# Kernel optimization log

Measured on AMD Instinct MI355X. Metric: run time of the kernel, lower is better.

The kernel has to match this reference:

```python
import jax, jax.numpy as jnp
from jax import lax
import numpy as np

D_MODEL = 1024
BATCH = 2
SEQ = 8192
DEPTH = 2
DEC_BATCH = 32
DEC_SEQ = 64
PAST_LEN = 2048

CHUNK = 64
Q_BLOCK = 128
ROPE_THETA = 10000.0
RMS_EPS = 1e-6
NEG_INF = -1e30
N_HEADS_A = 8
HEAD_DIM_A = 64
N_KV_A = 2
N_IDX = 4
D_IDX = 64
TOPK_MAX = 256
N_HEADS_R = 8
HEAD_DIM_R = 64
D_DECAY_LORA = 64
D_A_LORA = 64
GN_EPS = 64e-5
N_HEADS_M = 4
HEAD_DIM_M = 128
N_MEM = 256
N_BRANCH = 3
D_A = N_HEADS_A * HEAD_DIM_A
D_KV_A = N_KV_A * HEAD_DIM_A
D_R = N_HEADS_R * HEAD_DIM_R
D_M = N_HEADS_M * HEAD_DIM_M
D_SHIFT = 3 * D_R + D_DECAY_LORA + D_A_LORA
IN_SIZES = (D_A, D_KV_A, D_KV_A, N_IDX * D_IDX, D_IDX, N_IDX, D_A, D_SHIFT, D_R, D_M, D_M, N_BRANCH * D_MODEL)
D_IN = 2 * D_A + 2 * D_KV_A + N_IDX * D_IDX + D_IDX + N_IDX + D_SHIFT + D_R + 2 * D_M + N_BRANCH * D_MODEL


def _rmsnorm(x, g):
    xf = x.astype(jnp.float32)
    y = xf * lax.rsqrt(jnp.mean(xf * xf, axis=-1, keepdims=True) + RMS_EPS)
    return (y * g.astype(jnp.float32)).astype(x.dtype)


def _rotary(x, pos):
    d = x.shape[-1]
    inv = ROPE_THETA ** (-jnp.arange(0, d, 2, dtype=jnp.float32) / d)
    ang = pos.astype(jnp.float32)[:, None] * inv[None, :]
    cos = jnp.cos(ang)[None, :, None, :]
    sin = jnp.sin(ang)[None, :, None, :]
    xf = x.astype(jnp.float32)
    x1, x2 = xf[..., : d // 2], xf[..., d // 2:]
    return jnp.concatenate([x1 * cos - x2 * sin, x1 * sin + x2 * cos], axis=-1).astype(x.dtype)


def _split_cols(p):
    offs = np.cumsum(np.array(IN_SIZES))[:-1].tolist()
    return jnp.split(p, offs, axis=-1)


def _dsa_block(q, qi, wi, qpos, k_all, v_all, ki_all, topk):
    B, Tb, H, dh = q.shape
    kpos = jnp.arange(k_all.shape[1])
    s = jnp.einsum('bthd,bsd->bths', qi, ki_all, preferred_element_type=jnp.float32) * (D_IDX ** -0.5)
    score = jnp.einsum('bth,bths->bts', wi.astype(jnp.float32), jax.nn.relu(s))
    admissible = (kpos[None, :] // CHUNK) <= (qpos[:, None] // CHUNK)
    score = jnp.where(admissible[None], score, NEG_INF)
    _, idx = lax.top_k(score, topk)
    valid = (idx // CHUNK) <= (qpos[None, :, None] // CHUNK)
    take = jax.vmap(lambda a, i: a[i])
    k_sel = take(k_all, idx)
    v_sel = take(v_all, idx)
    qg = q.reshape(B, Tb, N_KV_A, H // N_KV_A, dh)
    logits = jnp.einsum('btjgd,btnjd->btjgn', qg, k_sel, preferred_element_type=jnp.float32) * (dh ** -0.5)
    logits = jnp.where(valid[:, :, None, None, :], logits, NEG_INF)
    p = jax.nn.softmax(logits, axis=-1).astype(v_sel.dtype)
    o = jnp.einsum('btjgn,btnjd->btjgd', p, v_sel)
    return o.reshape(B, Tb, H, dh)


def _dsa(q, qi, wi, qpos, k_all, v_all, ki_all, topk):
    B, T = q.shape[:2]
    qb = Q_BLOCK if T % Q_BLOCK == 0 else T
    nb = T // qb

    def blk(a):
        return jnp.moveaxis(a.reshape((B, nb, qb) + a.shape[2:]), 1, 0)

    o = lax.map(lambda args: _dsa_block(*args, k_all, v_all, ki_all, topk),
                (blk(q), blk(qi), blk(wi), qpos.reshape(nb, qb)))
    return jnp.moveaxis(o, 0, 1).reshape(q.shape)


def _rwkv(shifted, state0, w0, w2, a0, a2, k_k, k_a, r_k, ln_w, ln_b):
    f32 = jnp.float32
    B, T, _ = shifted.shape
    r, k, v, wl, al = jnp.split(shifted, [D_R, 2 * D_R, 3 * D_R, 3 * D_R + D_DECAY_LORA], axis=-1)
    w = -jax.nn.softplus(-(w0 + jnp.tanh(wl) @ w2).astype(f32)) - 0.5
    decay = jnp.exp(-jnp.exp(w))
    a = jax.nn.sigmoid((a0 + al @ a2).astype(f32))
    heads = lambda t: t.astype(f32).reshape(B, T, N_HEADS_R, HEAD_DIM_R)
    kk = heads(k * k_k)
    kk = kk / jnp.maximum(jnp.sqrt(jnp.sum(kk * kk, axis=-1, keepdims=True)), 1e-12)
    k = k.astype(f32) * (1.0 + (a - 1.0) * k_a.astype(f32))
    r, k, v, a, decay = heads(r), heads(k), heads(v), heads(a), heads(decay)

    def step(S, inp):
        rt, wt, kt, vt, at, bt = inp
        sa = jnp.einsum('bhij,bhj->bhi', S, at)
        S = S * wt[:, :, None, :] + sa[..., None] * bt[:, :, None, :] + vt[..., None] * kt[:, :, None, :]
        return S, jnp.einsum('bhij,bhj->bhi', S, rt)

    tm = lambda t: jnp.moveaxis(t, 1, 0)
    S_T, y = lax.scan(step, state0.astype(f32), (tm(r), tm(decay), tm(k), tm(v), tm(-kk), tm(kk * a)))
    y = jnp.moveaxis(y, 0, 1)
    mu = jnp.mean(y, axis=-1, keepdims=True)
    var = jnp.mean(jnp.square(y - mu), axis=-1, keepdims=True)
    y = ((y - mu) * lax.rsqrt(var + GN_EPS)).reshape(B, T, D_R) * ln_w.astype(f32) + ln_b.astype(f32)
    bonus = jnp.sum(r * k * r_k.astype(f32), axis=-1, keepdims=True) * v
    y = y + bonus.reshape(B, T, D_R)
    return y.astype(shifted.dtype), S_T


def _mem_kv(mem, g, w_kv):
    B = mem.shape[0]
    mk, mv = jnp.split(_rmsnorm(mem, g) @ w_kv, 2, axis=-1)
    return (mk.reshape(B, N_MEM, N_HEADS_M, HEAD_DIM_M), mv.reshape(B, N_MEM, N_HEADS_M, HEAD_DIM_M))


def _mem_attn(q, mem_k, mem_v):
    logits = jnp.einsum('bthd,bmhd->bthm', q, mem_k, preferred_element_type=jnp.float32) * (HEAD_DIM_M ** -0.5)
    p = jax.nn.softmax(logits, axis=-1).astype(mem_v.dtype)
    return jnp.einsum('bthm,bmhd->bthd', p, mem_v)


def _layer(x, past_k, past_v, past_ki, wkv0, shift0, mem_k, mem_v,
           norm_g, w_in, mu_shift, w0, w2, a0, a2, k_k, k_a, r_k, ln_w, ln_b,
           w_br_a, w_br_r, w_br_m, w_out):
    B, T, _ = x.shape
    pos0 = past_k.shape[1]
    h = _rmsnorm(x, norm_g)
    q, k, v, qi, ki, wi, za, sh, zb, qm, zm, gates = _split_cols(h @ w_in)
    pos = pos0 + jnp.arange(T)
    q = _rotary(q.reshape(B, T, N_HEADS_A, HEAD_DIM_A), pos)
    k = _rotary(k.reshape(B, T, N_KV_A, HEAD_DIM_A), pos)
    v = v.reshape(B, T, N_KV_A, HEAD_DIM_A)
    qi = _rotary(qi.reshape(B, T, N_IDX, D_IDX), pos)
    ki = _rotary(ki.reshape(B, T, 1, D_IDX), pos)[:, :, 0]
    wi = wi * (N_IDX ** -0.5)
    k_all = jnp.concatenate([past_k.astype(k.dtype), k], axis=1)
    v_all = jnp.concatenate([past_v.astype(v.dtype), v], axis=1)
    ki_all = jnp.concatenate([past_ki.astype(ki.dtype), ki], axis=1)
    topk = min(TOPK_MAX, (pos0 + T) // 4)
    o_a = _dsa(q, qi, wi, pos, k_all, v_all, ki_all, topk).reshape(B, T, D_A) * jax.nn.silu(za)
    prev = jnp.concatenate([shift0.astype(sh.dtype), sh[:, :-1]], axis=1)
    shifted = sh + (prev - sh) * mu_shift
    y_r, wkv_T = _rwkv(shifted, wkv0, w0, w2, a0, a2, k_k, k_a, r_k, ln_w, ln_b)
    o_r = y_r * jax.nn.silu(zb)
    o_m = _mem_attn(qm.reshape(B, T, N_HEADS_M, HEAD_DIM_M), mem_k, mem_v).reshape(B, T, D_M) * jax.nn.silu(zm)
    g_a, g_r, g_m = jnp.split(jax.nn.sigmoid(gates), N_BRANCH, axis=-1)
    merged = g_a * (o_a @ w_br_a) + g_r * (o_r @ w_br_r) + g_m * (o_m @ w_br_m)
    x = x + merged @ w_out
    return x, k, v, ki, wkv_T, sh[:, -1:]


def setup_inputs(seed: int = 0) -> dict:
    key = jax.random.key(seed)
    ks = iter(jax.random.split(key, 48))
    f32 = jnp.float32
    nrm = lambda shape, scale=1.0: scale * jax.random.normal(next(ks), shape, f32)
    unif = lambda shape, lo, hi: jax.random.uniform(next(ks), shape, f32, lo, hi)
    return {
        'x_prompt': nrm((BATCH, SEQ, D_MODEL)),
        'x_sample': nrm((DEC_BATCH, DEC_SEQ, D_MODEL)),
        'mem_prompt': nrm((BATCH, N_MEM, D_MODEL)),
        'cache_k': nrm((DEPTH, DEC_BATCH, PAST_LEN, N_KV_A, HEAD_DIM_A)),
        'cache_v': nrm((DEPTH, DEC_BATCH, PAST_LEN, N_KV_A, HEAD_DIM_A)),
        'cache_kidx': nrm((DEPTH, DEC_BATCH, PAST_LEN, D_IDX)),
        'state_wkv': nrm((DEPTH, DEC_BATCH, N_HEADS_R, HEAD_DIM_R, HEAD_DIM_R), 0.5),
        'state_shift': nrm((DEPTH, DEC_BATCH, 1, D_SHIFT)),
        'cache_mem_k': nrm((DEPTH, DEC_BATCH, N_MEM, N_HEADS_M, HEAD_DIM_M)),
        'cache_mem_v': nrm((DEPTH, DEC_BATCH, N_MEM, N_HEADS_M, HEAD_DIM_M)),
        'norm_g': 1.0 + nrm((DEPTH, D_MODEL), 0.02),
        'w_in': nrm((DEPTH, D_MODEL, D_IN), D_MODEL ** -0.5),
        'mu_shift': unif((DEPTH, D_SHIFT), 0.0, 1.0),
        'w0': unif((DEPTH, D_R), -6.0, 1.0),
        'w2': nrm((DEPTH, D_DECAY_LORA, D_R), 0.5 * D_DECAY_LORA ** -0.5),
        'a0': nrm((DEPTH, D_R), 0.1),
        'a2': nrm((DEPTH, D_A_LORA, D_R), 0.5 * D_A_LORA ** -0.5),
        'k_k': 0.85 + nrm((DEPTH, D_R), 0.02),
        'k_a': 1.0 + nrm((DEPTH, D_R), 0.02),
        'r_k': nrm((DEPTH, N_HEADS_R, HEAD_DIM_R), 0.1),
        'ln_x_w': 1.0 + nrm((DEPTH, D_R), 0.02),
        'ln_x_b': nrm((DEPTH, D_R), 0.02),
        'mem_norm_g': 1.0 + nrm((DEPTH, D_MODEL), 0.02),
        'w_mem_kv': nrm((DEPTH, D_MODEL, 2 * D_M), D_MODEL ** -0.5),
        'w_br_a': nrm((DEPTH, D_A, D_MODEL), D_A ** -0.5),
        'w_br_r': nrm((DEPTH, D_R, D_MODEL), D_R ** -0.5),
        'w_br_m': nrm((DEPTH, D_M, D_MODEL), D_M ** -0.5),
        'w_out': nrm((DEPTH, D_MODEL, D_MODEL), D_MODEL ** -0.5),
        'final_norm_g': 1.0 + nrm((D_MODEL,), 0.02),
    }


def reference(x_prompt, x_sample, mem_prompt, cache_k, cache_v, cache_kidx, state_wkv, state_shift,
              cache_mem_k, cache_mem_v, norm_g, w_in, mu_shift, w0, w2, a0, a2, k_k, k_a, r_k,
              ln_x_w, ln_x_b, mem_norm_g, w_mem_kv, w_br_a, w_br_r, w_br_m, w_out, final_norm_g):
    B = x_prompt.shape[0]
    dt = x_prompt.dtype
    xp, xs = x_prompt, x_sample
    pk, pv, pki, pwkv, psh, pmk, pmv = [], [], [], [], [], [], []
    sk, sv, ski, swkv, ssh = [], [], [], [], []
    for l in range(DEPTH):
        lw = (norm_g[l], w_in[l], mu_shift[l], w0[l], w2[l], a0[l], a2[l], k_k[l], k_a[l], r_k[l],
              ln_x_w[l], ln_x_b[l], w_br_a[l], w_br_r[l], w_br_m[l], w_out[l])
        mk, mv = _mem_kv(mem_prompt, mem_norm_g[l], w_mem_kv[l])
        empty_kv = jnp.zeros((B, 0, N_KV_A, HEAD_DIM_A), dt)
        xp, k_n, v_n, ki_n, wkv_n, sh_n = _layer(
            xp, empty_kv, empty_kv, jnp.zeros((B, 0, D_IDX), dt),
            jnp.zeros((B, N_HEADS_R, HEAD_DIM_R, HEAD_DIM_R), jnp.float32),
            jnp.zeros((B, 1, D_SHIFT), dt), mk, mv, *lw)
        pk.append(k_n); pv.append(v_n); pki.append(ki_n); pwkv.append(wkv_n); psh.append(sh_n)
        pmk.append(mk); pmv.append(mv)
        xs, k_n, v_n, ki_n, wkv_n, sh_n = _layer(
            xs, cache_k[l], cache_v[l], cache_kidx[l], state_wkv[l], state_shift[l],
            cache_mem_k[l], cache_mem_v[l], *lw)
        sk.append(k_n); sv.append(v_n); ski.append(ki_n); swkv.append(wkv_n); ssh.append(sh_n)
    y_prompt = _rmsnorm(xp, final_norm_g)
# ... rest of the reference not shown
```

## Files before the change

kernel.hip:

```cpp
#include <hip/hip_runtime.h>
#include <hip/hip_cooperative_groups.h>
#include <stdint.h>
#include <stdio.h>
#include <string.h>
namespace cg = cooperative_groups;

#define DI __device__ __forceinline__
#define PROBE_SKIP 2
typedef unsigned short bf16_t;
typedef __attribute__((ext_vector_type(8))) short bf16x8;
typedef __attribute__((ext_vector_type(4))) float f32x4;
typedef __attribute__((ext_vector_type(2))) float f32x2;

constexpr int DM = 1024;
constexpr int TP = 16384;
constexpr int TOK = 18432;
constexpr int DIN = 7876;
constexpr int N1 = 3328;
constexpr int N2 = 4608;
constexpr int RS = 1792;
constexpr int DSH = 1664;
constexpr int SMEM = 73728;
constexpr int SLOT = SMEM - 16;
constexpr int NROWS = 16384 + 32 * 2112;

constexpr size_t O_Y = 0;
constexpr size_t O_KP = 18874368;
constexpr size_t O_VP = O_KP + 4194304;
constexpr size_t O_KIP = O_VP + 4194304;
constexpr size_t O_WKVP = O_KIP + 2097152;
constexpr size_t O_SHP = O_WKVP + 131072;
constexpr size_t O_MKP = O_SHP + 6656;
constexpr size_t O_MVP = O_MKP + 524288;
constexpr size_t O_KS = O_MVP + 524288;
constexpr size_t O_VS = O_KS + 524288;
constexpr size_t O_KIS = O_VS + 524288;
constexpr size_t O_WKVS = O_KIS + 262144;
constexpr size_t O_SHS = O_WKVS + 2097152;

struct Params {
  const float *x_prompt, *x_sample, *mem_prompt, *cache_k, *cache_v, *cache_kidx, *state_wkv, *state_shift,
      *cache_mem_k, *cache_mem_v, *norm_g, *w_in, *mu_shift, *w0, *w2, *a0, *a2, *k_k, *k_a, *r_k, *ln_w, *ln_b,
      *mem_norm_g, *w_mem_kv, *w_br_a, *w_br_r, *w_br_m, *w_out, *final_g;
  float* out;
  bf16_t *Wt1, *Wt2, *Wmem, *Wbr, *Wout, *cmvT, *pmvT, *memn, *hb, *qa, *qi, *qm, *o_r, *merged, *G, *KB, *VB, *KIB;
  float *rope, *wi, *R, *yscan, *bnd, *bonus;
  unsigned* ctr;
};

DI int otid() { int t = __builtin_amdgcn_workitem_id_x(); asm volatile("" : "+v"(t)); return t; }
typedef __bf16 bf16x2_t __attribute__((ext_vector_type(2)));
DI unsigned pack2(float a, float b) {
  const f32x2 v = {a, b};
  const bf16x2_t r = __builtin_convertvector(v, bf16x2_t);
  return __builtin_bit_cast(unsigned, r);
}
DI bf16_t f2bf(float f) { return (bf16_t)(pack2(f, f) & 0xFFFFu); }
DI float bf2f(bf16_t b) { return __uint_as_float(((unsigned)b) << 16); }
DI bf16x8 cvt8(const float* p) {
  float4 x = *(const float4*)p, y = *(const float4*)(p + 4);
  union { bf16x8 v; unsigned u[4]; } r;
  r.u[0] = pack2(x.x, x.y); r.u[1] = pack2(x.z, x.w); r.u[2] = pack2(y.x, y.y); r.u[3] = pack2(y.z, y.w);
  return r.v;
}
template <int CTRL> DI float dpp_add(float x) {
  int y = __builtin_amdgcn_update_dpp(0, __float_as_int(x), CTRL, 0xF, 0xF, false);
  return x + __int_as_float(y);
}
DI float rowsum16(float x) {
  x = dpp_add<0xB1>(x);
  x = dpp_add<0x4E>(x);
  x = dpp_add<0x141>(x);
  x = dpp_add<0x140>(x);
  return x;
}
DI float wave_sum(float v) {
  v = rowsum16(v);
  const float a = __int_as_float(__builtin_amdgcn_readlane(__float_as_int(v), 0));
  const float b = __int_as_float(__builtin_amdgcn_readlane(__float_as_int(v), 16));
  const float c = __int_as_float(__builtin_amdgcn_readlane(__float_as_int(v), 32));
  const float d = __int_as_float(__builtin_amdgcn_readlane(__float_as_int(v), 48));
  return (a + b) + (c + d);
}
typedef unsigned u32x2 __attribute__((ext_vector_type(2)));
DI float red4_sum(float x) {
  const u32x2 r = __builtin_amdgcn_permlane16_swap(__float_as_uint(x), __float_as_uint(x), false, false);
  const float s = __uint_as_float(r.x) + __uint_as_float(r.y);
  const u32x2 q = __builtin_amdgcn_permlane32_swap(__float_as_uint(s), __float_as_uint(s), false, false);
  return __uint_as_float(q.x) + __uint_as_float(q.y);
}
DI float red4_max(float x) {
  const u32x2 r = __builtin_amdgcn_permlane16_swap(__float_as_uint(x), __float_as_uint(x), false, false);
  const float s = fmaxf(__uint_as_float(r.x), __uint_as_float(r.y));
  const u32x2 q = __builtin_amdgcn_permlane32_swap(__float_as_uint(s), __float_as_uint(s), false, false);
  return fmaxf(__uint_as_float(q.x), __uint_as_float(q.y));
}
DI float sigmoidf_(float x) { return __builtin_amdgcn_rcpf(1.f + __expf(-x)); }
DI float siluf_(float x) { return x * __builtin_amdgcn_rcpf(1.f + __expf(-x)); }
DI f32x4 mfma16(bf16x8 a, bf16x8 b, f32x4 c) { return __builtin_amdgcn_mfma_f32_16x16x32_bf16(a, b, c, 0, 0, 0); }

DI const float* xrow_ptr(const Params& p, int l, int tok) {
  if (l == 0) return tok < TP ? p.x_prompt + (size_t)tok * DM : p.x_sample + (size_t)(tok - TP) * DM;
  return p.out + (size_t)tok * DM;
}


DI unsigned xcc_id() { return (unsigned)__builtin_amdgcn_s_getreg((3 << 11) | 20) & 0xFu; }
struct GBar { unsigned* w; unsigned xcc, mycen, nx, k; };
DI void gbar_init(GBar& g, unsigned* w) {
  g.w = w; g.xcc = (unsigned)__builtin_amdgcn_readfirstlane((int)xcc_id()); g.k = 0;
  unsigned nx = 0, mycen = 0;
  for (unsigned x = 0; x < 16; x++) {
    const unsigned c = __hip_atomic_load(&w[64 + 64 * x], __ATOMIC_RELAXED, __HIP_MEMORY_SCOPE_AGENT);
    if (c) nx++;
    if (x == g.xcc) mycen = c;
  }
  g.nx = (unsigned)__builtin_amdgcn_readfirstlane((int)nx);
  g.mycen = (unsigned)__builtin_amdgcn_readfirstlane((int)mycen);
}
DI void gbar(GBar& g) {
  g.k++;
  asm volatile("s_waitcnt vmcnt(0) lgkmcnt(0)" ::: "memory");
  __syncthreads();
  if (otid() == 0) {
    const unsigned a = __hip_atomic_fetch_add(&g.w[1152 + 64 * g.xcc], 1u, __ATOMIC_RELAXED, __HIP_MEMORY_SCOPE_AGENT) + 1u;
    if (a == g.k * g.mycen) {
      __builtin_amdgcn_fence(__ATOMIC_RELEASE, "agent");
      asm volatile("s_waitcnt vmcnt(0)" ::: "memory");
      __hip_atomic_fetch_add(&g.w[2240], 1u, __ATOMIC_RELAXED, __HIP_MEMORY_SCOPE_AGENT);
    }
    while (__hip_atomic_load(&g.w[2240], __ATOMIC_RELAXED, __HIP_MEMORY_SCOPE_AGENT) < g.k * g.nx) __builtin_amdgcn_s_sleep(1);
    __builtin_amdgcn_fence(__ATOMIC_ACQUIRE, "agent");
    asm volatile("s_waitcnt vmcnt(0)" ::: "memory");
  }
  __syncthreads();
}

DI int colmap(int kind, int n) {
  if (kind == 1) {
    if (n < 1092) return n;
    if (n < 1152) return -1;
    if (n < 2816) return 1604 + (n - 1152);
    return 3780 + (n - 2816);
  } else if (kind == 2) {
    if (n < 512) return 1092 + n;
    if (n < 1024) return 3268 + (n - 512);
    if (n < 1536) return 4292 + (n - 1024);
    return 4804 + (n - 1536);
  }
  return n;
}
DI void transpose_tile(const float* __restrict__ src, int ldsrc, int kind, int k0, int n0, bf16_t* __restrict__ dst,
                       int lddst, float* tile) {
  const int tid = otid();
  float v[16];
#pragma unroll
  for (int r = 0; r < 16; r++) {
    const int kk = r * 4 + (tid >> 6), nn = tid & 63;
    const int sc = colmap(kind, n0 + nn);
    v[r] = sc >= 0 ? src[(size_t)(k0 + kk) * ldsrc + sc] : 0.f;
  }
  __syncthreads();
#pragma unroll
  for (int r = 0; r < 16; r++) tile[(r * 4 + (tid >> 6)) * 65 + (tid & 63)] = v[r];
  __syncthreads();
#pragma unroll
  for (int r = 0; r < 8; r++) {
    const int nn = r * 8 + (tid >> 5), kk = (tid & 31) * 2;
    *(unsigned*)(dst + (size_t)(n0 + nn) * lddst + k0 + kk) = pack2(tile[kk * 65 + nn], tile[(kk + 1) * 65 + nn]);
  }
}
DI void norm_row_bf16(const float* __restrict__ x, const float* __restrict__ g, bf16_t* __restrict__ dst) {
  const int lane = otid() & 63;
  float4 v[4];
  float ss = 0.f;
#pragma unroll
  for (int i = 0; i < 4; i++) {
    v[i] = *(const float4*)(x + i * 256 + lane * 4);
    ss += v[i].x * v[i].x + v[i].y * v[i].y + v[i].z * v[i].z + v[i].w * v[i].w;
// ... 573 lines not shown
      float vn = v;
      if (s < 15) {
        w4n = *(const f32x4*)(bb + (s + 1) * 64 + jq * 4);
        r4n = *(const f32x4*)(bb + 1024 + (s + 1) * 64 + jq * 4);
        k4n = *(const f32x4*)(bb + 2048 + (s + 1) * 64 + jq * 4);
        a4n = *(const f32x4*)(bb + 3072 + (s + 1) * 64 + jq * 4);
        b4n = *(const f32x4*)(bb + 4096 + (s + 1) * 64 + jq * 4);
        vn = vb[(s + 1) * 16 + wave * 4 + g4];
      }
      __builtin_amdgcn_sched_barrier(0);
      const f32x2 vv = {v, v};
      const f32x2 t = Sa * a4.lo + Sb * a4.hi;
      const f32x2 na = Sa * w4.lo + vv * k4.lo;
      const f32x2 nb = Sb * w4.hi + vv * k4.hi;
      const float sa = rowsum16(t.x + t.y);
      const f32x2 sv = {sa, sa};
      Sa = na + sv * b4.lo;
      Sb = nb + sv * b4.hi;
      const f32x2 yy = Sa * r4.lo + Sb * r4.hi;
      const float y = rowsum16(yy.x + yy.y);
      ykeep = (jq == s) ? y : ykeep;
      w4 = w4n; r4 = r4n; k4 = k4n; a4 = a4n; b4 = b4n; v = vn;
    }
    if (!dry) *yo = ykeep;
    if (more) sstore((c + 1) & 1);
    __syncthreads();
  }
  float* so = isP ? p.out + O_WKVP + ((size_t)((l * 2 + b) * 8 + h) * 64 + i) * 64 + jq * 4
                  : p.out + O_WKVS + ((size_t)((l * 32 + b) * 8 + h) * 64 + i) * 64 + jq * 4;
  if (!dry) *(float4*)so = make_float4(Sa.x, Sa.y, Sb.x, Sb.y);
  __builtin_amdgcn_s_setprio(0);
}

DI void mem_task(const Params& p, int l, int tok0, char* smem, const bool dry) {
  bf16_t* st = (bf16_t*)smem;
  const int tid = otid(), lane = tid & 63, wave = tid >> 6;
  const int g4 = lane >> 4, cl = lane & 15;
  const TokInfo ti = tokinfo(tok0);
  const float* Kb = ti.isP ? p.out + O_MKP + (size_t)(l * 2 + ti.b) * 256 * 512
                           : p.cache_mem_k + (size_t)(l * 32 + ti.b) * 256 * 512;
  const bf16_t* Vb = ti.isP ? p.pmvT + (size_t)(l * 2 + ti.b) * 4 * 128 * 256
                            : p.cmvT + (size_t)(l * 32 + ti.b) * 4 * 128 * 256;
  const int q0 = tok0 + wave * 16;
  for (int h = 0; h < 4; h++) {
    bf16x8 qf[4];
#pragma unroll
    for (int ks = 0; ks < 4; ks++) qf[ks] = *(const bf16x8*)(p.qm + (size_t)(q0 + cl) * 512 + h * 128 + ks * 32 + g4 * 8);
    __syncthreads();
    {
      const float* kp = Kb + (size_t)(tid >> 5) * 512 + h * 128 + (tid & 31) * 4;
      bf16_t* sp = st + (tid >> 5) * 136 + (tid & 31) * 4;
#pragma unroll 1
      for (int hb2 = 0; hb2 < 4; hb2++) {
        float4 kv[8];
#pragma unroll
        for (int u = 0; u < 8; u++) kv[u] = *(const float4*)(kp + (size_t)u * 8 * 512);
#pragma unroll
        for (int u = 0; u < 8; u++) {
          uint2 w;
          w.x = pack2(kv[u].x, kv[u].y);
          w.y = pack2(kv[u].z, kv[u].w);
          *(uint2*)(sp + u * 8 * 136) = w;
        }
        kp += 64 * 512;
        sp += 64 * 136;
      }
    }
    __syncthreads();
    f32x4 S[16];
#pragma unroll
    for (int mt = 0; mt < 16; mt++) {
      f32x4 a = (f32x4){0.f, 0.f, 0.f, 0.f};
      const bf16_t* kr = st + (mt * 16 + cl) * 136 + g4 * 8;
#pragma unroll
      for (int ks = 0; ks < 4; ks++) a = mfma16(*(const bf16x8*)(kr + ks * 32), qf[ks], a);
      S[mt] = a;
      if ((mt & 1) == 1) __builtin_amdgcn_sched_barrier(0);
    }
    float m = -1e30f;
#pragma unroll
    for (int mt = 0; mt < 16; mt++)
#pragma unroll
      for (int r = 0; r < 4; r++) m = fmaxf(m, S[mt][r]);
    m = red4_max(m);
    float sum = 0.f;
#pragma unroll
    for (int mt = 0; mt < 16; mt++)
#pragma unroll
      for (int r = 0; r < 4; r++) {
        const float e = __expf(S[mt][r] - m);
        S[mt][r] = e;
        sum += e;
      }
    sum = red4_sum(sum);
    const float inv = __builtin_amdgcn_rcpf(sum);
    __syncthreads();
    {
      const bf16_t* vp = Vb + (size_t)h * 128 * 256 + (size_t)(tid >> 5) * 256 + (tid & 31) * 8;
      bf16_t* sp = st + (tid >> 5) * 264 + (tid & 31) * 8;
#pragma unroll 1
      for (int hb2 = 0; hb2 < 2; hb2++) {
        uint4 vv[8];
#pragma unroll
        for (int u = 0; u < 8; u++) vv[u] = *(const uint4*)(vp + (size_t)u * 8 * 256);
#pragma unroll
        for (int u = 0; u < 8; u++) *(uint4*)(sp + u * 8 * 264) = vv[u];
        vp += 64 * 256;
        sp += 64 * 264;
      }
    }
    __syncthreads();
    f32x4 o[8];
#pragma unroll
    for (int dt = 0; dt < 8; dt++) o[dt] = (f32x4){0.f, 0.f, 0.f, 0.f};
#pragma unroll
    for (int kk = 0; kk < 8; kk++) {
      union { bf16x8 v; unsigned u[4]; } pf;
      pf.u[0] = pack2(S[2 * kk][0], S[2 * kk][1]);
      pf.u[1] = pack2(S[2 * kk][2], S[2 * kk][3]);
      pf.u[2] = pack2(S[2 * kk + 1][0], S[2 * kk + 1][1]);
      pf.u[3] = pack2(S[2 * kk + 1][2], S[2 * kk + 1][3]);
#pragma unroll
      for (int dt = 0; dt < 8; dt++) {
        const bf16_t* vr = st + (dt * 16 + cl) * 264 + (2 * kk) * 16 + g4 * 4;
        union { bf16x8 v; uint2 u[2]; } vf;
        vf.u[0] = *(const uint2*)vr;
        vf.u[1] = *(const uint2*)(vr + 16);
        o[dt] = mfma16(vf.v, pf.v, o[dt]);
      }
      __builtin_amdgcn_sched_barrier(0);
    }
#pragma unroll
    for (int dt = 0; dt < 8; dt++) {
      uint2 stv;
      stv.x = pack2(o[dt][0] * inv, o[dt][1] * inv);
      stv.y = pack2(o[dt][2] * inv, o[dt][3] * inv);
      if (!dry) *(uint2*)(p.qm + (size_t)(q0 + cl) * 512 + h * 128 + dt * 16 + g4 * 4) = stv;
    }
  }
}

DI unsigned mono_key(float f) {
  const int u = __float_as_int(f + 0.0f);
  return (unsigned)u ^ ((unsigned)(u >> 31) | 0x80000000u);
}
DI float relu_(float x) { return __builtin_amdgcn_fmed3f(x, 0.f, __builtin_inff()); }

DI void dsa_task(const Params& p, int l, int isP, int b, int tq, char* smem, const bool dry) {
  unsigned* hist = (unsigned*)smem;
  unsigned short* idxl = (unsigned short*)(smem + 16384);
  unsigned short* tiel = (unsigned short*)smem;
  bf16_t* kst = (bf16_t*)(smem + 24576);
  float* pl = (float*)(smem + 24576);
  float* op = (float*)(smem + 32768);
  float* ml = (float*)(smem + 40960);
  unsigned* cnt = (unsigned*)(smem + 61440);
  unsigned* res = (unsigned*)(smem + 61504);
  unsigned* ccnt = (unsigned*)(smem + 61632);
  unsigned* ovf = (unsigned*)(smem + 61696);
  unsigned* ckey = (unsigned*)(smem + 61952);
  unsigned* cidx = (unsigned*)(smem + 66048);
  const int tid = otid(), lane = tid & 63, wave = tid >> 6;
  const int g4 = lane >> 4, cl = lane & 15;
  const int tokq0 = (isP ? b * 8192 : TP + b * 64) + tq;
  const int S = isP ? ((tq >> 6) + 1) * 64 : 2112;
  const size_t seqbase = isP ? (size_t)b * 8192 : (size_t)16384 + (size_t)b * 2112;
  const bf16_t* KIs = p.KIB + seqbase * 64;
  const bf16_t* Ks = p.KB + seqbase * 128;
  const bf16_t* Vs = p.VB + seqbase * 128;
  const int nsel = S < 256 ? S : 256;
  __syncthreads();
  if (S <= 256) {
    for (int e = tid; e < 16 * 256; e += 256) idxl[e] = (unsigned short)(e & 255);
  } else {
    const int qloc = wave * 4 + g4;
    bf16x8 aq0, aq1;
    {
// ... 78 lines not shown
                const unsigned c = atomicAdd(&ccnt[qloc], 1u);
                if (c < 64u) { ckey[qloc * 64 + c] = key; cidx[qloc * 64 + c] = (unsigned)kidx; }
              }
              const unsigned long long bm = __ballot(tz);
              if (bm != 0ull) {
                const unsigned mg = (unsigned)(bm >> (g4 * 16)) & 0xFFFFu;
                const unsigned rank = tiecnt + __popc(mg & ((1u << cl) - 1u));
                if (tz && rank < need) tiel[qloc * 256 + rank] = (unsigned short)kidx;
                tiecnt += __popc(mg);
              }
            } else {
              if (key > prefix) {
                const unsigned slot = atomicAdd(&cnt[qloc], 1u);
                if (slot < 256u) idxl[qloc * 256 + slot] = (unsigned short)kidx;
              }
              const bool eq = (key == prefix);
              const unsigned long long bm = __ballot(eq);
              if (bm != 0ull) {
                const unsigned mg = (unsigned)(bm >> (g4 * 16)) & 0xFFFFu;
                const unsigned rank = tiecnt + __popc(mg & ((1u << cl) - 1u));
                if (eq && rank < need) idxl[qloc * 256 + G + rank] = (unsigned short)kidx;
                tiecnt += __popc(mg);
              }
            }
          }
        }
      }
#undef KLOAD
      __syncthreads();
      if (kind == 0) {
        const unsigned* hq = hist + qloc * 256;
        const int top = 255 - 16 * cl;
        unsigned sum = 0u;
#pragma unroll
        for (int u = 0; u < 16; u++) sum += hq[top - u];
        unsigned incl = sum;
#pragma unroll
        for (int d = 1; d < 16; d <<= 1) {
          const unsigned t = __shfl_up(incl, d, 16);
          if (cl >= d) incl += t;
        }
        const unsigned excl = incl - sum;
        if (excl < need && incl >= need) {
          unsigned cum = excl;
          int bsel = top - 15;
          unsigned above = excl;
          bool found = false;
#pragma unroll
          for (int u = 0; u < 16; u++) {
            const unsigned c = hq[top - u];
            if (!found && cum + c >= need) { bsel = top - u; above = cum; found = true; }
            cum += c;
          }
          res[qloc * 2] = (unsigned)bsel;
          res[qloc * 2 + 1] = above;
        }
        __syncthreads();
        const unsigned bstar = res[qloc * 2], above = res[qloc * 2 + 1];
        need -= above;
        prefix = (prefix << 8) | bstar;
      } else if (kind == 1) {
        const unsigned c = ccnt[qloc];
        if (c > 64u) {
          if (cl == 0) *ovf = 1u;
        } else {
          for (unsigned i = cl; i < c; i += 16) {
            const unsigned ki = ckey[qloc * 64 + i], ii = cidx[qloc * 64 + i];
            unsigned rank = 0u;
            for (unsigned j = 0; j < c; j++) {
              const unsigned kj = ckey[qloc * 64 + j], ij = cidx[qloc * 64 + j];
              rank += (kj > ki || (kj == ki && ij < ii)) ? 1u : 0u;
            }
            if (rank < need) idxl[qloc * 256 + G + rank] = (unsigned short)ii;
          }
          const unsigned nso = c < need ? c : need;
          for (unsigned t = cl; t < need - nso; t += 16) idxl[qloc * 256 + G + nso + t] = tiel[qloc * 256 + t];
        }
        __syncthreads();
        if (*ovf == 0u) break;
      }
    }
  }
  __syncthreads();
  const bool active = wave * 64 < nsel;
  unsigned vreg[64];
  bf16x8 kf[2][4][2];
  if (active) {
    const int mypos = idxl[wave * 64 + lane];
#pragma unroll
    for (int n = 0; n < 64; n++) {
      const int pos = __builtin_amdgcn_readlane(mypos, n);
      vreg[n] = *(const unsigned*)(Vs + (size_t)pos * 128 + 2 * lane);
    }
#pragma unroll
    for (int tt = 0; tt < 4; tt++) {
      const int pos = idxl[wave * 64 + tt * 16 + cl];
#pragma unroll
      for (int j = 0; j < 2; j++) {
        const bf16_t* kr = Ks + (size_t)pos * 128 + j * 64 + g4 * 8;
        kf[j][tt][0] = *(const bf16x8*)kr;
        kf[j][tt][1] = *(const bf16x8*)(kr + 32);
      }
    }
  }
  for (int qq = 0; qq < 16; qq++) {
    const int tok = tokq0 + qq;
    const int qn = qq < 15 ? qq + 1 : 15;
    if (active) {
#pragma unroll
      for (int j = 0; j < 2; j++) {
        const bf16_t* qp = p.qa + (size_t)tok * 512 + (j * 4 + (cl & 3)) * 64 + g4 * 8;
        const bf16x8 bq0 = *(const bf16x8*)qp;
        const bf16x8 bq1 = *(const bf16x8*)(qp + 32);
        f32x4 lg[4];
#pragma unroll
        for (int tt = 0; tt < 4; tt++) {
          f32x4 a = (f32x4){0.f, 0.f, 0.f, 0.f};
          a = mfma16(kf[j][tt][0], bq0, a);
          a = mfma16(kf[j][tt][1], bq1, a);
          lg[tt] = a;
        }
        float m = -1e30f;
#pragma unroll
        for (int tt = 0; tt < 4; tt++)
#pragma unroll
          for (int r = 0; r < 4; r++) m = fmaxf(m, lg[tt][r]);
        m = red4_max(m);
        float sum = 0.f;
#pragma unroll
        for (int tt = 0; tt < 4; tt++)
#pragma unroll
          for (int r = 0; r < 4; r++) {
            const float e = __expf(lg[tt][r] - m);
            lg[tt][r] = e;
            sum += e;
          }
        sum = red4_sum(sum);
        if (cl < 4) {
#pragma unroll
          for (int tt = 0; tt < 4; tt++)
#pragma unroll
            for (int r = 0; r < 4; r++) pl[((wave * 2 + j) * 64 + tt * 16 + g4 * 4 + r) * 4 + cl] = lg[tt][r];
          if (g4 == 0) {
            ml[(wave * 8 + j * 4 + cl) * 2] = m;
            ml[(wave * 8 + j * 4 + cl) * 2 + 1] = sum;
          }
        }
      }
#pragma unroll
      for (int tt = 0; tt < 4; tt++) {
        const int pos = idxl[qn * 256 + wave * 64 + tt * 16 + cl];
#pragma unroll
        for (int j = 0; j < 2; j++) {
          const bf16_t* kr = Ks + (size_t)pos * 128 + j * 64 + g4 * 8;
          kf[j][tt][0] = *(const bf16x8*)kr;
          kf[j][tt][1] = *(const bf16x8*)(kr + 32);
        }
      }
    } else {
      if (lane < 8) {
        ml[(wave * 8 + lane) * 2] = -1e30f;
        ml[(wave * 8 + lane) * 2 + 1] = 0.f;
      }
    }
    __syncthreads();
    {
      float ac[4][2];
#pragma unroll
      for (int g = 0; g < 4; g++) { ac[g][0] = 0.f; ac[g][1] = 0.f; }
      const int jv = lane >> 5;
      if (active) {
#pragma unroll
        for (int n = 0; n < 64; n++) {
          const float4 p4 = *(const float4*)(pl + ((wave * 2 + jv) * 64 + n) * 4);
          const float vx = __uint_as_float(vreg[n] << 16), vy = __uint_as_float(vreg[n] & 0xFFFF0000u);
          ac[0][0] += p4.x * vx; ac[0][1] += p4.x * vy;
          ac[1][0] += p4.y * vx; ac[1][1] += p4.y * vy;
          ac[2][0] += p4.z * vx; ac[2][1] += p4.z * vy;
          ac[3][0] += p4.w * vx; ac[3][1] += p4.w * vy;
        }
        const int mypos = idxl[qn * 256 + wave * 64 + lane];
#pragma unroll
        for (int n = 0; n < 64; n++) {
          const int pos = __builtin_amdgcn_readlane(mypos, n);
          vreg[n] = *(const unsigned*)(Vs + (size_t)pos * 128 + 2 * lane);
        }
      }
#pragma unroll
      for (int g = 0; g < 4; g++)
        *(float2*)(op + (wave * 8 + jv * 4 + g) * 64 + ((2 * lane) & 63)) = make_float2(ac[g][0], ac[g][1]);
    }
    __syncthreads();
    {
      const int e = tid * 2, head = e >> 6, d = e & 63;
      float M = -1e30f;
#pragma unroll
      for (int w = 0; w < 4; w++) M = fmaxf(M, ml[(w * 8 + head) * 2]);
      float den = 0.f, n0 = 0.f, n1 = 0.f;
#pragma unroll
      for (int w = 0; w < 4; w++) {
        const float f = __expf(ml[(w * 8 + head) * 2] - M);
        den += ml[(w * 8 + head) * 2 + 1] * f;
        const float2 o2 = *(const float2*)(op + (w * 8 + head) * 64 + d);
        n0 += o2.x * f;
        n1 += o2.y * f;
      }
      const float inv = __builtin_amdgcn_rcpf(den);
      if (!dry) *(unsigned*)(p.qa + (size_t)tok * 512 + e) = pack2(n0 * inv, n1 * inv);
    }
    __syncthreads();
  }
}

DI void mixer_phase(const Params& p, int l, char* smem, const bool dry = false, const int ci = 0) {
  const int tid = otid();
  const int NTASK = 64 + 1024 + 1024 + 128 + 288;
  bool first = true;
  for (;;) {
    int id;
    if (first && blockIdx.x < 64) {
      id = blockIdx.x;
    } else {
      __syncthreads();
      if (tid == 0) *(int*)(smem + SLOT) = 64 + (int)atomicAdd(&p.ctr[l + ci], 1u);
      __syncthreads();
      id = *(const int*)(smem + SLOT);
    }
    first = false;
    if (id >= NTASK) break;
    const int d = id - 64;
    if (id < 64 || d >= 1440) {
      int isP, b, h, rg;
      if (id < 64) { isP = 1; b = id >> 5; h = (id >> 2) & 7; rg = id & 3; }
      else { const int s = d - 1440; isP = 0; b = s >> 5; h = (s >> 2) & 7; rg = s & 3; }
      if (!(dry && (PROBE_SKIP & 2))) scan_task(p, l, isP, b, h, rg, smem, dry);
    } else if (d < 896 || d >= 1184) {
      int isP, b, tq;
      if (d < 768) { isP = 1; b = d & 1; tq = (511 - (d >> 1)) * 16; }
      else if (d < 896) { const int s = d - 768; isP = 0; b = s >> 2; tq = (s & 3) * 16; }
      else { const int s = d - 1184; isP = 1; b = s & 1; tq = (127 - (s >> 1)) * 16; }
      if (!(dry && (PROBE_SKIP & 1))) dsa_task(p, l, isP, b, tq, smem, dry);
    } else {
      if (!(dry && (PROBE_SKIP & 4))) mem_task(p, l, (d - 896) * 64, smem, dry);
    }
  }
}

DI void post_phase(const Params& p, int l) {
  const int tid = otid(), lane = tid & 63, wave = tid >> 6;
  for (int tok = blockIdx.x * 4 + wave; tok < TOK; tok += gridDim.x * 4) {
    float y[8], lw[8], lb[8], vv[8], bo[8];
    const bf16_t* vb = (const bf16_t*)(p.R + (size_t)tok * RS + 512) + 1024;
#pragma unroll
    for (int h = 0; h < 8; h++) {
      const int c = h * 64 + lane;
      y[h] = p.yscan[(size_t)tok * 512 + c];
      lw[h] = p.ln_w[l * 512 + c];
      lb[h] = p.ln_b[l * 512 + c];
      vv[h] = bf2f(vb[c]);
      bo[h] = p.bonus[(size_t)tok * 8 + h];
    }
#pragma unroll
    for (int h = 0; h < 8; h++) {
      const float mean = wave_sum(y[h]) * (1.f / 64.f);
      const float dv = y[h] - mean;
      const float var = wave_sum(dv * dv) * (1.f / 64.f);
      const float yn = dv * rsqrtf(var + 64e-5f) * lw[h] + lb[h];
      y[h] = yn + bo[h] * vv[h];
    }
#pragma unroll
    for (int h = 0; h < 8; h++) p.o_r[(size_t)tok * 512 + h * 64 + lane] = f2bf(y[h]);
  }
}

DI void gemm2_phase(const Params& p, int l, char* smem, const bool dry = false) {
  bf16_t* sm = (bf16_t*)smem;
  const int tid = otid(), lane = tid & 63, wave = tid >> 6;
  const int wm = wave >> 1, wn = wave & 1, g4 = lane >> 4, cl = lane & 15;
  const int slots = gridDim.x >> 3, slot = blockIdx.x >> 3;
  for (int e = slot;; e += slots) {
    int mt, nt;
    if (!xcd_tile(e, 36, mt, nt)) break;
    f32x4 acc[4][4];
    zero_acc(acc);
    gemm_kloop(p.hb + (size_t)mt * 128 * DM, DM, p.Wt2 + ((size_t)l * N2 + nt * 128) * DM, DM, DM, sm, acc);
    const int nb = nt * 128 + wn * 64;
    if (dry) {
      if (acc[0][0][0] == 1.2345e30f) p.wi[0] = acc[1][1][1] + acc[2][2][2] + acc[3][3][3];
    } else if (nb < 1536) {
      bf16_t* base = (nb < 512 ? p.qa : nb < 1024 ? p.o_r : p.qm) + (nb & 511) + cl;
      bf16_t old[4][4][4];
#pragma unroll
      for (int i = 0; i < 4; i++)
#pragma unroll
// ... 236 lines not shown
```

Before: 4.174 ms.

## Compute sparse-attention PV product with MFMA via LDS transpose reads, double-buffer partials

Replaces the scalar FMA P·V accumulation over gathered values (held as 64 per-lane registers) in the sparse attention phase with bf16 MFMA. Gathered V rows are staged per wave in LDS and read back with ds_read_tr16 transposed loads, and the softmax probabilities are packed into bf16 MFMA operands. Partial outputs and max/sum scratch are double-buffered by query parity, which removes one block barrier per query, and the permlane reductions become shfl_xor. The changes trade extra LDS traffic and lower probability precision (bf16) for far fewer VALU operations and barriers.

```diff
diff --git a/kernel.hip b/kernel.hip
--- a/kernel.hip
+++ b/kernel.hip
@@ -82,19 +82,10 @@
   const float d = __int_as_float(__builtin_amdgcn_readlane(__float_as_int(v), 48));
   return (a + b) + (c + d);
 }
-typedef unsigned u32x2 __attribute__((ext_vector_type(2)));
-DI float red4_sum(float x) {
-  const u32x2 r = __builtin_amdgcn_permlane16_swap(__float_as_uint(x), __float_as_uint(x), false, false);
-  const float s = __uint_as_float(r.x) + __uint_as_float(r.y);
-  const u32x2 q = __builtin_amdgcn_permlane32_swap(__float_as_uint(s), __float_as_uint(s), false, false);
-  return __uint_as_float(q.x) + __uint_as_float(q.y);
-}
-DI float red4_max(float x) {
-  const u32x2 r = __builtin_amdgcn_permlane16_swap(__float_as_uint(x), __float_as_uint(x), false, false);
-  const float s = fmaxf(__uint_as_float(r.x), __uint_as_float(r.y));
-  const u32x2 q = __builtin_amdgcn_permlane32_swap(__float_as_uint(s), __float_as_uint(s), false, false);
-  return fmaxf(__uint_as_float(q.x), __uint_as_float(q.y));
-}
+typedef __attribute__((address_space(3))) const char* lds_cptr;
+typedef short v4i16_t __attribute__((ext_vector_type(4)));
+typedef __attribute__((ext_vector_type(4))) short s16x4;
+DI s16x4 vtr(lds_cptr p) { return __builtin_bit_cast(s16x4, __builtin_amdgcn_ds_read_tr16_b64_v4i16((__attribute__((address_space(3))) v4i16_t*)p)); }
 DI float sigmoidf_(float x) { return __builtin_amdgcn_rcpf(1.f + __expf(-x)); }
 DI float siluf_(float x) { return x * __builtin_amdgcn_rcpf(1.f + __expf(-x)); }
 DI f32x4 mfma16(bf16x8 a, bf16x8 b, f32x4 c) { return __builtin_amdgcn_mfma_f32_16x16x32_bf16(a, b, c, 0, 0, 0); }
@@ -834,7 +825,8 @@
     for (int mt = 0; mt < 16; mt++)
 #pragma unroll
       for (int r = 0; r < 4; r++) m = fmaxf(m, S[mt][r]);
-    m = red4_max(m);
+    m = fmaxf(m, __shfl_xor(m, 16));
+    m = fmaxf(m, __shfl_xor(m, 32));
     float sum = 0.f;
 #pragma unroll
     for (int mt = 0; mt < 16; mt++)
@@ -844,7 +836,8 @@
         S[mt][r] = e;
         sum += e;
       }
-    sum = red4_sum(sum);
+    sum += __shfl_xor(sum, 16);
+    sum += __shfl_xor(sum, 32);
     const float inv = __builtin_amdgcn_rcpf(sum);
     __syncthreads();
     {
@@ -1089,16 +1082,29 @@
     }
   }
   __syncthreads();
+  float* opq = (float*)smem;
+  float* mlq = (float*)(smem + 61952);
+  char* vst = smem + 24576 + wave * 9216;
   const bool active = wave * 64 < nsel;
-  unsigned vreg[64];
+  uint4 vq0, vq1, vq2, vq3, vq4, vq5, vq6, vq7, vq8, vq9, vq10, vq11, vq12, vq13, vq14, vq15;
   bf16x8 kf[2][4][2];
   if (active) {
-    const int mypos = idxl[wave * 64 + lane];
-#pragma unroll
-    for (int n = 0; n < 64; n++) {
-      const int pos = __builtin_amdgcn_readlane(mypos, n);
-      vreg[n] = *(const unsigned*)(Vs + (size_t)pos * 128 + 2 * lane);
-    }
+    vq0 = *(const uint4*)(Vs + (size_t)idxl[wave * 64 + 0 + g4] * 128 + cl * 8);
+    vq1 = *(const uint4*)(Vs + (size_t)idxl[wave * 64 + 4 + g4] * 128 + cl * 8);
+    vq2 = *(const uint4*)(Vs + (size_t)idxl[wave * 64 + 8 + g4] * 128 + cl * 8);
+    vq3 = *(const uint4*)(Vs + (size_t)idxl[wave * 64 + 12 + g4] * 128 + cl * 8);
+    vq4 = *(const uint4*)(Vs + (size_t)idxl[wave * 64 + 16 + g4] * 128 + cl * 8);
+    vq5 = *(const uint4*)(Vs + (size_t)idxl[wave * 64 + 20 + g4] * 128 + cl * 8);
+    vq6 = *(const uint4*)(Vs + (size_t)idxl[wave * 64 + 24 + g4] * 128 + cl * 8);
+    vq7 = *(const uint4*)(Vs + (size_t)idxl[wave * 64 + 28 + g4] * 128 + cl * 8);
+    vq8 = *(const uint4*)(Vs + (size_t)idxl[wave * 64 + 32 + g4] * 128 + cl * 8);
+    vq9 = *(const uint4*)(Vs + (size_t)idxl[wave * 64 + 36 + g4] * 128 + cl * 8);
+    vq10 = *(const uint4*)(Vs + (size_t)idxl[wave * 64 + 40 + g4] * 128 + cl * 8);
+    vq11 = *(const uint4*)(Vs + (size_t)idxl[wave * 64 + 44 + g4] * 128 + cl * 8);
+    vq12 = *(const uint4*)(Vs + (size_t)idxl[wave * 64 + 48 + g4] * 128 + cl * 8);
+    vq13 = *(const uint4*)(Vs + (size_t)idxl[wave * 64 + 52 + g4] * 128 + cl * 8);
+    vq14 = *(const uint4*)(Vs + (size_t)idxl[wave * 64 + 56 + g4] * 128 + cl * 8);
+    vq15 = *(const uint4*)(Vs + (size_t)idxl[wave * 64 + 60 + g4] * 128 + cl * 8);
 #pragma unroll
     for (int tt = 0; tt < 4; tt++) {
       const int pos = idxl[wave * 64 + tt * 16 + cl];
@@ -1113,7 +1119,11 @@
   for (int qq = 0; qq < 16; qq++) {
     const int tok = tokq0 + qq;
     const int qn = qq < 15 ? qq + 1 : 15;
+    float* opb = opq + (qq & 1) * 2048;
+    float* mlb = mlq + (qq & 1) * 64;
     if (active) {
+      union PB { bf16x8 v; unsigned u[4]; };
+      PB pb[2][2];
 #pragma unroll
       for (int j = 0; j < 2; j++) {
         const bf16_t* qp = p.qa + (size_t)tok * 512 + (j * 4 + (cl & 3)) * 64 + g4 * 8;
@@ -1132,7 +1142,8 @@
         for (int tt = 0; tt < 4; tt++)
 #pragma unroll
           for (int r = 0; r < 4; r++) m = fmaxf(m, lg[tt][r]);
-        m = red4_max(m);
+        m = fmaxf(m, __shfl_xor(m, 16));
+        m = fmaxf(m, __shfl_xor(m, 32));
         float sum = 0.f;
 #pragma unroll
         for (int tt = 0; tt < 4; tt++)
@@ -1142,16 +1153,18 @@
             lg[tt][r] = e;
             sum += e;
           }
-        sum = red4_sum(sum);
-        if (cl < 4) {
-#pragma unroll
-          for (int tt = 0; tt < 4; tt++)
-#pragma unroll
-            for (int r = 0; r < 4; r++) pl[((wave * 2 + j) * 64 + tt * 16 + g4 * 4 + r) * 4 + cl] = lg[tt][r];
-          if (g4 == 0) {
-            ml[(wave * 8 + j * 4 + cl) * 2] = m;
-            ml[(wave * 8 + j * 4 + cl) * 2 + 1] = sum;
-          }
+        sum += __shfl_xor(sum, 16);
+        sum += __shfl_xor(sum, 32);
+#pragma unroll
+        for (int sI = 0; sI < 2; sI++) {
+          pb[j][sI].u[0] = pack2(lg[2 * sI][0], lg[2 * sI][1]);
+          pb[j][sI].u[1] = pack2(lg[2 * sI][2], lg[2 * sI][3]);
+          pb[j][sI].u[2] = pack2(lg[2 * sI + 1][0], lg[2 * sI + 1][1]);
+          pb[j][sI].u[3] = pack2(lg[2 * sI + 1][2], lg[2 * sI + 1][3]);
+        }
+        if (cl < 4 && g4 == 0) {
+          mlb[(wave * 8 + j * 4 + cl) * 2] = m;
+          mlb[(wave * 8 + j * 4 + cl) * 2 + 1] = sum;
         }
       }
 #pragma unroll
@@ -1164,59 +1177,104 @@
           kf[j][tt][1] = *(const bf16x8*)(kr + 32);
         }
       }
+      f32x4 o[2][4];
+#pragma unroll
+      for (int j = 0; j < 2; j++)
+#pragma unroll
+        for (int dt = 0; dt < 4; dt++) o[j][dt] = (f32x4){0.f, 0.f, 0.f, 0.f};
+      const lds_cptr vb = (lds_cptr)(vst + (g4 * 4 + (cl >> 2)) * 288 + (cl & 3) * 8);
+      {
+        *(uint4*)(vst + (0 + g4) * 288 + cl * 16) = vq0;
+        *(uint4*)(vst + (4 + g4) * 288 + cl * 16) = vq1;
+        *(uint4*)(vst + (8 + g4) * 288 + cl * 16) = vq2;
+        *(uint4*)(vst + (12 + g4) * 288 + cl * 16) = vq3;
+        *(uint4*)(vst + (16 + g4) * 288 + cl * 16) = vq4;
+        *(uint4*)(vst + (20 + g4) * 288 + cl * 16) = vq5;
+        *(uint4*)(vst + (24 + g4) * 288 + cl * 16) = vq6;
+        *(uint4*)(vst + (28 + g4) * 288 + cl * 16) = vq7;
+        __builtin_amdgcn_wave_barrier();
+#pragma unroll
+        for (int j = 0; j < 2; j++)
+#pragma unroll
+          for (int dt = 0; dt < 4; dt++) {
+            const s16x4 alo = vtr(vb + (j * 64 + dt * 16) * 2);
+            const s16x4 ahi = vtr(vb + (j * 64 + dt * 16) * 2 + 16 * 288);
+            const bf16x8 af = __builtin_shufflevector(alo, ahi, 0, 1, 2, 3, 4, 5, 6, 7);
+            o[j][dt] = mfma16(af, pb[j][0].v, o[j][dt]);
+          }
+        __builtin_amdgcn_wave_barrier();
+      }
+      {
+        *(uint4*)(vst + (0 + g4) * 288 + cl * 16) = vq8;
+        *(uint4*)(vst + (4 + g4) * 288 + cl * 16) = vq9;
+        *(uint4*)(vst + (8 + g4) * 288 + cl * 16) = vq10;
+        *(uint4*)(vst + (12 + g4) * 288 + cl * 16) = vq11;
+        *(uint4*)(vst + (16 + g4) * 288 + cl * 16) = vq12;
+        *(uint4*)(vst + (20 + g4) * 288 + cl * 16) = vq13;
+        *(uint4*)(vst + (24 + g4) * 288 + cl * 16) = vq14;
+        *(uint4*)(vst + (28 + g4) * 288 + cl * 16) = vq15;
+        __builtin_amdgcn_wave_barrier();
+#pragma unroll
+        for (int j = 0; j < 2; j++)
+#pragma unroll
+          for (int dt = 0; dt < 4; dt++) {
+            const s16x4 alo = vtr(vb + (j * 64 + dt * 16) * 2);
+            const s16x4 ahi = vtr(vb + (j * 64 + dt * 16) * 2 + 16 * 288);
+            const bf16x8 af = __builtin_shufflevector(alo, ahi, 0, 1, 2, 3, 4, 5, 6, 7);
+            o[j][dt] = mfma16(af, pb[j][1].v, o[j][dt]);
+          }
+        __builtin_amdgcn_wave_barrier();
+      }
+      vq0 = *(const uint4*)(Vs + (size_t)idxl[qn * 256 + wave * 64 + 0 + g4] * 128 + cl * 8);
+      vq1 = *(const uint4*)(Vs + (size_t)idxl[qn * 256 + wave * 64 + 4 + g4] * 128 + cl * 8);
+      vq2 = *(const uint4*)(Vs + (size_t)idxl[qn * 256 + wave * 64 + 8 + g4] * 128 + cl * 8);
+      vq3 = *(const uint4*)(Vs + (size_t)idxl[qn * 256 + wave * 64 + 12 + g4] * 128 + cl * 8);
+      vq4 = *(const uint4*)(Vs + (size_t)idxl[qn * 256 + wave * 64 + 16 + g4] * 128 + cl * 8);
+      vq5 = *(const uint4*)(Vs + (size_t)idxl[qn * 256 + wave * 64 + 20 + g4] * 128 + cl * 8);
+      vq6 = *(const uint4*)(Vs + (size_t)idxl[qn * 256 + wave * 64 + 24 + g4] * 128 + cl * 8);
+      vq7 = *(const uint4*)(Vs + (size_t)idxl[qn * 256 + wave * 64 + 28 + g4] * 128 + cl * 8);
+      vq8 = *(const uint4*)(Vs + (size_t)idxl[qn * 256 + wave * 64 + 32 + g4] * 128 + cl * 8);
+      vq9 = *(const uint4*)(Vs + (size_t)idxl[qn * 256 + wave * 64 + 36 + g4] * 128 + cl * 8);
+      vq10 = *(const uint4*)(Vs + (size_t)idxl[qn * 256 + wave * 64 + 40 + g4] * 128 + cl * 8);
+      vq11 = *(const uint4*)(Vs + (size_t)idxl[qn * 256 + wave * 64 + 44 + g4] * 128 + cl * 8);
+      vq12 = *(const uint4*)(Vs + (size_t)idxl[qn * 256 + wave * 64 + 48 + g4] * 128 + cl * 8);
+      vq13 = *(const uint4*)(Vs + (size_t)idxl[qn * 256 + wave * 64 + 52 + g4] * 128 + cl * 8);
+      vq14 = *(const uint4*)(Vs + (size_t)idxl[qn * 256 + wave * 64 + 56 + g4] * 128 + cl * 8);
+      vq15 = *(const uint4*)(Vs + (size_t)idxl[qn * 256 + wave * 64 + 60 + g4] * 128 + cl * 8);
+      if (cl < 4) {
+#pragma unroll
+        for (int j = 0; j < 2; j++)
+#pragma unroll
+          for (int dt = 0; dt < 4; dt++) *(f32x4*)(opb + (wave * 8 + j * 4 + cl) * 64 + dt * 16 + g4 * 4) = o[j][dt];
+      }
     } else {
       if (lane < 8) {
-        ml[(wave * 8 + lane) * 2] = -1e30f;
-        ml[(wave * 8 + lane) * 2 + 1] = 0.f;
-      }
-    }
-    __syncthreads();
-    {
-      float ac[4][2];
-#pragma unroll
-      for (int g = 0; g < 4; g++) { ac[g][0] = 0.f; ac[g][1] = 0.f; }
-      const int jv = lane >> 5;
-      if (active) {
-#pragma unroll
-        for (int n = 0; n < 64; n++) {
-          const float4 p4 = *(const float4*)(pl + ((wave * 2 + jv) * 64 + n) * 4);
-          const float vx = __uint_as_float(vreg[n] << 16), vy = __uint_as_float(vreg[n] & 0xFFFF0000u);
-          ac[0][0] += p4.x * vx; ac[0][1] += p4.x * vy;
-          ac[1][0] += p4.y * vx; ac[1][1] += p4.y * vy;
-          ac[2][0] += p4.z * vx; ac[2][1] += p4.z * vy;
-          ac[3][0] += p4.w * vx; ac[3][1] += p4.w * vy;
-        }
-        const int mypos = idxl[qn * 256 + wave * 64 + lane];
-#pragma unroll
-        for (int n = 0; n < 64; n++) {
-          const int pos = __builtin_amdgcn_readlane(mypos, n);
-          vreg[n] = *(const unsigned*)(Vs + (size_t)pos * 128 + 2 * lane);
-        }
-      }
-#pragma unroll
-      for (int g = 0; g < 4; g++)
-        *(float2*)(op + (wave * 8 + jv * 4 + g) * 64 + ((2 * lane) & 63)) = make_float2(ac[g][0], ac[g][1]);
+        mlb[(wave * 8 + lane) * 2] = -1e30f;
+        mlb[(wave * 8 + lane) * 2 + 1] = 0.f;
+      }
+      *(f32x4*)(opb + wave * 512 + lane * 8) = (f32x4){0.f, 0.f, 0.f, 0.f};
+      *(f32x4*)(opb + wave * 512 + lane * 8 + 4) = (f32x4){0.f, 0.f, 0.f, 0.f};
     }
     __syncthreads();
     {
       const int e = tid * 2, head = e >> 6, d = e & 63;
       float M = -1e30f;
 #pragma unroll
-      for (int w = 0; w < 4; w++) M = fmaxf(M, ml[(w * 8 + head) * 2]);
+      for (int w = 0; w < 4; w++) M = fmaxf(M, mlb[(w * 8 + head) * 2]);
       float den = 0.f, n0 = 0.f, n1 = 0.f;
 #pragma unroll
       for (int w = 0; w < 4; w++) {
-        const float f = __expf(ml[(w * 8 + head) * 2] - M);
-        den += ml[(w * 8 + head) * 2 + 1] * f;
-        const float2 o2 = *(const float2*)(op + (w * 8 + head) * 64 + d);
+        const float f = __expf(mlb[(w * 8 + head) * 2] - M);
+        den += mlb[(w * 8 + head) * 2 + 1] * f;
+        const float2 o2 = *(const float2*)(opb + (w * 8 + head) * 64 + d);
         n0 += o2.x * f;
         n1 += o2.y * f;
       }
       const float inv = __builtin_amdgcn_rcpf(den);
       if (!dry) *(unsigned*)(p.qa + (size_t)tok * 512 + e) = pack2(n0 * inv, n1 * inv);
     }
-    __syncthreads();
-  }
+  }
+  __syncthreads();
 }
 
 DI void mixer_phase(const Params& p, int l, char* smem, const bool dry = false, const int ci = 0) {
```

Measured after the change: 4.157 ms. Within noise of the previous version (-0.4%).
